# Performance work log

Measured on AMD Instinct MI355X. Metric: run time of the kernel, lower is better.

Reference implementation:

```python
"""Hybrid decoder layer with parallel head groups: macaron SwiGLU pair around a parallel
[sliding-window GQA with sinks + T5 relative bias + QK-norm | multi-scale causal pooling]
token mixer, followed by a Gemma-3n style gated per-layer input embedding.

Inputs:  x (BATCH, SEQ, D_MODEL) float32, p (DEPTH, BATCH, SEQ, PLE_DIM) float32, weights.
Output:  (BATCH, SEQ, D_MODEL).
"""
import math
import jax, jax.numpy as jnp
from jax import lax

D_MODEL = 1024
BATCH = 32
SEQ = 2048
DEPTH = 1

N_Q_HEADS = 8
N_KV_HEADS = 2
HEAD_DIM = 64
GQA_GROUP = N_Q_HEADS // N_KV_HEADS
ATTN_WIDTH = N_Q_HEADS * HEAD_DIM
KV_WIDTH = N_KV_HEADS * HEAD_DIM
WINDOW = 128
BLOCK = 128
N_BUCKETS = 32
MAX_DISTANCE = 128
POOL_WINDOWS = (2, 4, 8, 16)
N_POOL_GROUPS = len(POOL_WINDOWS)
POOL_WIDTH = D_MODEL // 2
POOL_GROUP_DIM = POOL_WIDTH // N_POOL_GROUPS
MIX_WIDTH = ATTN_WIDTH + POOL_WIDTH
IN_WIDTH = ATTN_WIDTH + 2 * KV_WIDTH + POOL_WIDTH
D_FF = 2816
MACARON_WEIGHT = 0.5
PLE_DIM = 256
EPS = 1e-6
NEG_INF = -1e30


def rms_norm(x, gain):
    xf = x.astype(jnp.float32)
    y = xf * lax.rsqrt(jnp.mean(xf * xf, axis=-1, keepdims=True) + EPS)
    return (y * gain.astype(jnp.float32)).astype(x.dtype)


def swiglu(h, w_gu, w_down):
    g, u = jnp.split(h @ w_gu, 2, axis=-1)
    return (jax.nn.silu(g) * u) @ w_down


def t5_bucket(dist):
    """Unidirectional T5 bucket of non-negative distance q - k."""
    n = jnp.maximum(dist, 0)
    max_exact = N_BUCKETS // 2
    nf = jnp.maximum(n, 1).astype(jnp.float32)
    large = max_exact + (jnp.log(nf / max_exact) / math.log(MAX_DISTANCE / max_exact)
                         * (N_BUCKETS - max_exact)).astype(jnp.int32)
    large = jnp.minimum(large, N_BUCKETS - 1)
    return jnp.where(n < max_exact, n, large)


def sliding_window_attention(q, k, v, rel_bias, sinks):
    """q (B,S,Hq,hd), k/v (B,S,Hkv,hd); banded causal window with per-head sink logit."""
    B, S = q.shape[0], q.shape[1]
    nb = S // BLOCK
    q = q.reshape(B, nb, BLOCK, N_KV_HEADS, GQA_GROUP, HEAD_DIM)
    k = k.reshape(B, nb, BLOCK, N_KV_HEADS, HEAD_DIM)
    v = v.reshape(B, nb, BLOCK, N_KV_HEADS, HEAD_DIM)
    pad = ((0, 0), (1, 0), (0, 0), (0, 0), (0, 0))
    k_ctx = jnp.concatenate([jnp.pad(k, pad)[:, :-1], k], axis=2)
    v_ctx = jnp.concatenate([jnp.pad(v, pad)[:, :-1], v], axis=2)
    scores = jnp.einsum('bnqhgd,bnkhd->bnhgqk', q, k_ctx).astype(jnp.float32)
    scores = scores * (1.0 / math.sqrt(HEAD_DIM))
    qi = jnp.arange(BLOCK)[:, None]
    kj = jnp.arange(2 * BLOCK)[None, :]
    dist = qi + BLOCK - kj
    bias = rel_bias[t5_bucket(dist)]
    bias = jnp.transpose(bias, (2, 0, 1)).reshape(
        N_KV_HEADS, GQA_GROUP, BLOCK, 2 * BLOCK).astype(jnp.float32)
    key_pos = jnp.arange(nb)[:, None, None] * BLOCK - BLOCK + kj[None]
    valid = ((dist >= 0) & (dist < WINDOW))[None] & (key_pos >= 0)
    scores = jnp.where(valid[None, :, None, None], scores + bias, NEG_INF)
    sink = jnp.broadcast_to(
        sinks.astype(jnp.float32).reshape(N_KV_HEADS, GQA_GROUP)[None, None, :, :, None, None],
        scores.shape[:-1] + (1,))
    probs = jax.nn.softmax(jnp.concatenate([scores, sink], axis=-1), axis=-1)[..., :-1]
    out = jnp.einsum('bnhgqk,bnkhd->bnqhgd', probs.astype(v.dtype), v_ctx)
    return out.reshape(B, S, ATTN_WIDTH)


def multiscale_pool(u, pool_w, pool_scale):
    """u (B,S,POOL_WIDTH): trailing mean over window w per channel group minus token,
    per-group linear map, per-channel scale."""
    B, S, _ = u.shape
    uf = u.astype(jnp.float32)
    c = jnp.pad(jnp.cumsum(uf, axis=1), ((0, 0), (1, 0), (0, 0)))
    t = jnp.arange(S)
    means = []
    for g, w in enumerate(POOL_WINDOWS):
        cg = c[..., g * POOL_GROUP_DIM:(g + 1) * POOL_GROUP_DIM]
        lo = jnp.maximum(t + 1 - w, 0)
        s = cg[:, 1:] - jnp.take(cg, lo, axis=1)
        cnt = (t + 1 - lo).astype(jnp.float32)[None, :, None]
        means.append(s / cnt)
    mean = jnp.stack(means, axis=2)
    d = (mean - uf.reshape(B, S, N_POOL_GROUPS, POOL_GROUP_DIM)).astype(u.dtype)
    y = jnp.einsum('bsgc,gcd->bsgd', d, pool_w).reshape(B, S, POOL_WIDTH)
    return y * pool_scale


def setup_inputs(seed: int = 0) -> dict:
    key = jax.random.key(seed)
    ks = jax.random.split(key, 24)
    f32 = jnp.float32

    def nrm(k, shape, scale):
        return jax.random.normal(k, shape, f32) * scale

    def gain(k, shape):
        return 1.0 + 0.05 * jax.random.normal(k, shape, f32)

    L = DEPTH
    return {
        "x": nrm(ks[0], (BATCH, SEQ, D_MODEL), 1.0),
        "p": nrm(ks[1], (DEPTH, BATCH, SEQ, PLE_DIM), 1.0),
        "ffn1_norm": gain(ks[2], (L, D_MODEL)),
        "ffn1_w_gu": nrm(ks[3], (L, D_MODEL, 2 * D_FF), D_MODEL ** -0.5),
        "ffn1_w_down": nrm(ks[4], (L, D_FF, D_MODEL), D_FF ** -0.5),
        "mix_norm": gain(ks[5], (L, D_MODEL)),
        "w_in": nrm(ks[6], (L, D_MODEL, IN_WIDTH), D_MODEL ** -0.5),
        "q_norm": gain(ks[7], (L, HEAD_DIM)),
        "k_norm": gain(ks[8], (L, HEAD_DIM)),
        "rel_bias": nrm(ks[9], (N_BUCKETS, N_Q_HEADS), 0.5),
        "sinks": nrm(ks[10], (L, N_Q_HEADS), 1.0),
        "pool_w": nrm(ks[11], (L, N_POOL_GROUPS, POOL_GROUP_DIM, POOL_GROUP_DIM), POOL_GROUP_DIM ** -0.5),
        "pool_scale": gain(ks[12], (L, POOL_WIDTH)),
        "w_out": nrm(ks[13], (L, MIX_WIDTH, D_MODEL), MIX_WIDTH ** -0.5),
        "ffn2_norm": gain(ks[14], (L, D_MODEL)),
        "ffn2_w_gu": nrm(ks[15], (L, D_MODEL, 2 * D_FF), D_MODEL ** -0.5),
        "ffn2_w_down": nrm(ks[16], (L, D_FF, D_MODEL), D_FF ** -0.5),
        "ple_norm": gain(ks[17], (L, D_MODEL)),
        "ple_w_gate": nrm(ks[18], (L, D_MODEL, D_MODEL), D_MODEL ** -0.5),
        "ple_b_gate": nrm(ks[19], (L, D_MODEL), 0.02),
        "ple_w_proj": nrm(ks[20], (L, PLE_DIM, D_MODEL), PLE_DIM ** -0.5),
        "ple_post_norm": gain(ks[21], (L, D_MODEL)),
    }


def reference(x, p, ffn1_norm, ffn1_w_gu, ffn1_w_down, mix_norm, w_in, q_norm, k_norm,
              rel_bias, sinks, pool_w, pool_scale, w_out, ffn2_norm, ffn2_w_gu, ffn2_w_down,
              ple_norm, ple_w_gate, ple_b_gate, ple_w_proj, ple_post_norm):
    B, S, _ = x.shape
    for i in range(DEPTH):
        x = x + MACARON_WEIGHT * swiglu(rms_norm(x, ffn1_norm[i]), ffn1_w_gu[i], ffn1_w_down[i])
        h = rms_norm(x, mix_norm[i])
        proj = h @ w_in[i]
        q, k, v, u = jnp.split(
            proj, [ATTN_WIDTH, ATTN_WIDTH + KV_WIDTH, ATTN_WIDTH + 2 * KV_WIDTH], axis=-1)
        q = rms_norm(q.reshape(B, S, N_Q_HEADS, HEAD_DIM), q_norm[i])
        k = rms_norm(k.reshape(B, S, N_KV_HEADS, HEAD_DIM), k_norm[i])
        v = v.reshape(B, S, N_KV_HEADS, HEAD_DIM)
        a = sliding_window_attention(q, k, v, rel_bias, sinks[i])
        m = multiscale_pool(u, pool_w[i], pool_scale[i])
        x = x + jnp.concatenate([a, m], axis=-1) @ w_out[i]
        x = x + MACARON_WEIGHT * swiglu(rms_norm(x, ffn2_norm[i]), ffn2_w_gu[i], ffn2_w_down[i])
        gate = jax.nn.sigmoid(rms_norm(x, ple_norm[i]) @ ple_w_gate[i] + ple_b_gate[i])
        e = rms_norm(p[i] @ ple_w_proj[i], ple_post_norm[i])
        x = x + gate * e
    return x
```

## Files before the change

### kernel.hip

```cpp
#include <hip/hip_runtime.h>
#include <hip/hip_cooperative_groups.h>
#include <cstdio>
#include <cstdint>
namespace cg = cooperative_groups;
#define MK_N_LAUNCHES 1
#define PG8_WGM 8
#define PH_REV 0
#define ATTN_SCHED_BAR 0
namespace pg8 {
#define PG8_LAS __attribute__((address_space(3)))
typedef unsigned short bf16_t;
typedef short bf16x8 __attribute__((ext_vector_type(8)));
typedef float f32x4 __attribute__((ext_vector_type(4)));
typedef unsigned u32x4 __attribute__((ext_vector_type(4)));
constexpr int BM = 256, BK = 64, HALF = 128, HTB = HALF * BK * 2  , STAGE_BYTES = 8 * HTB, NXCD = 8, WGM = PG8_WGM;

__host__ __device__ __forceinline__ int lds_byte(int r, int c) { const int st = (r >> 4) * 2 + (c >> 5), rr = r & 15, cc = c & 31, ob = rr * 64 + cc * 2; return st * 1024 + (ob ^ (((ob >> 9) & 1) << 5)); }
__host__ __device__ __forceinline__ void stage_rc(int b, int& R, int& C) { const int st = b / 1024, sb = b % 1024, swz = sb ^ (((sb >> 9) & 1) << 5); R = (st >> 1) * 16 + swz / 64; C = (st & 1) * 32 + (swz % 64) / 2; }
__host__ __device__ __forceinline__ int perm32(int rho) { const int n = rho >> 4, i = rho & 15; return 8 * (i >> 2) + 4 * n + (i & 3); }

struct Unit { int pm, pn; };
struct Gemm { const bf16_t* A; const bf16_t* Bt; int M, N, K; };

struct StaticOrder {
// ... 264 lines not shown
    __device__ __forceinline__ void operator()(const f32x4 (&acc)[2][2][4][2], const Unit& u, int wr, int wc, int fr, int fq) const {
        const int row0 = u.pm * 256 + wr * 64 + fr, pn = u.pn;
        const bool normed = (pn < 2) || (pn == 2 && wc < 2);
        f32x4 ggn[2][2];
        { const float* gn = (pn < 2) ? qg : kg;
#pragma unroll
          for (int bj = 0; bj < 2; ++bj)
#pragma unroll
              for (int n = 0; n < 2; ++n) ggn[bj][n] = normed ? *(const f32x4*)(gn + bj * 32 + 8 * fq + 4 * n) : (f32x4){1.f, 1.f, 1.f, 1.f}; }
        float rsv[2][4];
#pragma unroll
        for (int ai = 0; ai < 2; ++ai)
#pragma unroll
            for (int m = 0; m < 4; ++m) rsv[ai][m] = ssq[row0 + ai * 128 + m * 16];
        asm volatile("" ::: "memory");
#pragma unroll
        for (int ai = 0; ai < 2; ++ai)
#pragma unroll
            for (int m = 0; m < 4; ++m) {
                const int row = row0 + ai * 128 + m * 16;
                const float rs = rs_of(rsv[ai][m], 1.0f / D);
                f32x4 v[2][2];
#pragma unroll
                for (int bj = 0; bj < 2; ++bj)
#pragma unroll
                    for (int n = 0; n < 2; ++n) v[bj][n] = acc[ai][bj][m][n] * rs;
                if (normed) {
                    float s = (dot4(v[0][0]) + dot4(v[0][1])) + (dot4(v[1][0]) + dot4(v[1][1]));
                    s = quad_sum(s);
                    const float rq = rs_of(s, 1.0f / 64.0f);
                    const float sc = (pn < 2) ? rq * (0.125f * LOG2E) : rq;
#pragma unroll
                    for (int bj = 0; bj < 2; ++bj)
#pragma unroll
                        for (int n = 0; n < 2; ++n) v[bj][n] = v[bj][n] * ggn[bj][n] * sc;
                }
                bf16_t* p;
                if (pn < 2) p = Q + (size_t)row * 512 + (pn * 4 + wc) * 64;
                else if (pn == 2) p = (wc < 2) ? K + (size_t)row * 128 + wc * 64 : V + (size_t)row * 128 + (wc - 2) * 64;
                else p = Z + (size_t)row * 512 + (pn - 3) * 256 + wc * 64;
#pragma unroll
                for (int bj = 0; bj < 2; ++bj) *(u32x4*)(p + bj * 32 + 8 * fq) = pack8(v[bj][0], v[bj][1]);
            }
    }
};
struct EpiPP {
    static constexpr bool PERM = true, AFTER_DRAIN = false;
    bf16_t* PP; float* ssq; const float* pg;
    __device__ __forceinline__ void operator()(const f32x4 (&acc)[2][2][4][2], const Unit& u, int wr, int wc, int fr, int fq) const {
        const int row0 = u.pm * 256 + wr * 64 + fr, col0 = u.pn * 256 + wc * 32 + 8 * fq;
        f32x4 gg[2][2];
#pragma unroll
        for (int bj = 0; bj < 2; ++bj)
#pragma unroll
            for (int n = 0; n < 2; ++n) gg[bj][n] = *(const f32x4*)(pg + col0 + bj * 128 + 4 * n);
        asm volatile("" ::: "memory");
#pragma unroll
        for (int ai = 0; ai < 2; ++ai)
#pragma unroll
            for (int m = 0; m < 4; ++m) {
                const int row = row0 + ai * 128 + m * 16; float s = 0.f;
#pragma unroll
                for (int bj = 0; bj < 2; ++bj) {
                    const size_t off = (size_t)row * D + col0 + bj * 128;
                    *(u32x4*)(PP + off) = pack8(acc[ai][bj][m][0] * gg[bj][0], acc[ai][bj][m][1] * gg[bj][1]);
                    s += dot4(acc[ai][bj][m][0]) + dot4(acc[ai][bj][m][1]);
                }
                s = quad_sum(s);
                if (fq == 0) unsafeAtomicAdd(ssq + row, s);
            }
    }
};
struct EpiGate {
    static constexpr bool PERM = true, AFTER_DRAIN = false;
    float* OUT; const bf16_t* XBs; const bf16_t* PP; const float *ssq3, *ssqE, *bg;
    __device__ __forceinline__ void operator()(const f32x4 (&acc)[2][2][4][2], const Unit& u, int wr, int wc, int fr, int fq) const {
        typedef float f32x2 __attribute__((ext_vector_type(2)));
        const int row0 = u.pm * 256 + wr * 64 + fr, col0 = u.pn * 256 + wc * 32 + 8 * fq;
        f32x4 bb[2][2];
#pragma unroll
        for (int bj = 0; bj < 2; ++bj)
#pragma unroll
            for (int n = 0; n < 2; ++n) bb[bj][n] = *(const f32x4*)(bg + col0 + bj * 128 + 4 * n);
#pragma unroll
        for (int ai = 0; ai < 2; ++ai)
#pragma unroll
            for (int mp = 0; mp < 2; ++mp) {
                u32x4 xw[2][2], pw[2][2]; float s3[2], sE[2];
#pragma unroll
                for (int mm = 0; mm < 2; ++mm) {
                    const int row = row0 + ai * 128 + (2 * mp + mm) * 16; s3[mm] = ssq3[row]; sE[mm] = ssqE[row];
#pragma unroll
                    for (int bj = 0; bj < 2; ++bj) {
                        const size_t off = (size_t)row * D + col0 + bj * 128;
                        xw[mm][bj] = *(const u32x4*)(XBs + off); pw[mm][bj] = *(const u32x4*)(PP + off);
                    }
                }
                asm volatile("" ::: "memory");
#pragma unroll
                for (int mm = 0; mm < 2; ++mm) {
                    const int m = 2 * mp + mm; const float r3 = rs_of(s3[mm], 1.0f / D), rE = rs_of(sE[mm], 1.0f / D), nr3 = -r3 * LOG2E;
#pragma unroll
                    for (int bj = 0; bj < 2; ++bj) {
                        const size_t off = (size_t)(row0 + ai * 128 + m * 16) * D + col0 + bj * 128;
                        const unsigned pws[4] = {pw[mm][bj].x, pw[mm][bj].y, pw[mm][bj].z, pw[mm][bj].w}, xws[4] = {xw[mm][bj].x, xw[mm][bj].y, xw[mm][bj].z, xw[mm][bj].w};
                        f32x4 o[2];
#pragma unroll
                        for (int h = 0; h < 4; ++h) {
                            const int n = h >> 1, i0 = 2 * (h & 1);
                            const f32x2 ac = (f32x2){acc[ai][bj][m][n][i0], acc[ai][bj][m][n][i0 + 1]}, bv = (f32x2){bb[bj][n][i0], bb[bj][n][i0 + 1]};
                            const f32x2 t = ac * nr3 - bv * LOG2E; f32x2 ex; ex.x = __builtin_amdgcn_exp2f(t.x); ex.y = __builtin_amdgcn_exp2f(t.y);
                            const f32x2 dd = ex + 1.0f; f32x2 r; r.x = __builtin_amdgcn_rcpf(dd.x); r.y = __builtin_amdgcn_rcpf(dd.y);
                            const f32x2 ev = (f32x2){bflo(pws[h]), bfhi(pws[h])}, xv = (f32x2){bflo(xws[h]), bfhi(xws[h])};
                            const f32x2 ov = xv + r * (ev * rE);
                            o[n][i0] = ov.x; o[n][i0 + 1] = ov.y;
                        }
                        *(f32x4*)(OUT + off) = o[0]; *(f32x4*)(OUT + off + 4) = o[1];
                    }
                }
                asm volatile("" ::: "memory");
            }
    }
};

__device__ __forceinline__ void transpose_item(const float* W, int ldw, int K, const float* gain, bf16_t* WT, int k0, int c0, int j0, LAS float* scr, int lane) {
    float v[32];
#pragma unroll
    for (int i = 0; i < 32; ++i) { const int kk = 2 * i + (lane >> 5); v[i] = W[(size_t)(k0 + kk) * ldw + c0 + (lane & 31)]; }
#pragma unroll
    for (int i = 0; i < 32; ++i) { const int kk = 2 * i + (lane >> 5); scr[kk * 33 + (lane & 31)] = v[i]; }
    asm volatile("s_waitcnt lgkmcnt(0)" ::: "memory");
    const int c = lane & 7;
    f32x4 g0 = (f32x4){1.f, 1.f, 1.f, 1.f}, g1 = g0;
    if (gain) { g0 = *(const f32x4*)(gain + k0 + 8 * c); g1 = *(const f32x4*)(gain + k0 + 8 * c + 4); }
#pragma unroll
    for (int j = 0; j < 4; ++j) { const int n = (lane >> 3) + 8 * j; const LAS float* s = scr + (8 * c) * 33 + n;
        u32x4 o; o.x = pk2(s[0 * 33] * g0[0], s[1 * 33] * g0[1]); o.y = pk2(s[2 * 33] * g0[2], s[3 * 33] * g0[3]); o.z = pk2(s[4 * 33] * g1[0], s[5 * 33] * g1[1]); o.w = pk2(s[6 * 33] * g1[2], s[7 * 33] * g1[3]);
        *(u32x4*)(WT + (size_t)(j0 + n) * K + k0 + 8 * c) = o; }
    asm volatile("s_waitcnt lgkmcnt(0)" ::: "memory");
}
__device__ __forceinline__ int cmap_gu(int j0) { const int pn = j0 >> 8, r = j0 & 255; return ((r >> 7) ? FF : 0) + 128 * pn + (r & 127); }
__device__ __forceinline__ int cmap_win(int j0) { const int pn = j0 >> 8, r = j0 & 255; return 256 * pn + 64 * ((r & 127) >> 5) + 32 * (r >> 7); }

struct Args {
    const float* in[22]; float* out; unsigned char* ws; int ph_lo, ph_hi;
};
__device__ __forceinline__ const float* inp(const Args& a, int k) { asm volatile("" : "+s"(k)); return a.in[k]; }

__device__ __forceinline__ void prologue(const Args& a, LAS unsigned char* lds, int tid, int wave, int lane, int G) {
    unsigned char* ws = a.ws;
    LAS float* scr = (LAS float*)(lds + (wave & 3) * 16384);
    const bool xform = wave < 4;
    const int gw = blockIdx.x * 4 + (wave & 3), NGW = G * 4;
    if (xform) {
    constexpr int I_GU = (D / 64) * (NGU / 32), I_DN = (FF / 64) * (D / 32), I_WIN = (D / 64) * (768 / 32), I_SQ = (D / 64) * (D / 32), I_PR = (PLE / 64) * (D / 32);
    constexpr int NITEMS = 2 * I_GU + 2 * I_DN + I_WIN + 2 * I_SQ + I_PR;
    for (int it = gw; it < NITEMS; it += NGW) {
        int r = it;
        if (r < I_GU) { const int nb = NGU / 32, kb = r / nb, jb = r % nb; transpose_item(inp(a, 3), NGU, D, inp(a, 2), (bf16_t*)(ws + WS_WGU1), 64 * kb, cmap_gu(32 * jb), 32 * jb, scr, lane); continue; } r -= I_GU;
        if (r < I_GU) { const int nb = NGU / 32, kb = r / nb, jb = r % nb; transpose_item(inp(a, 15), NGU, D, inp(a, 14), (bf16_t*)(ws + WS_WGU2), 64 * kb, cmap_gu(32 * jb), 32 * jb, scr, lane); continue; } r -= I_GU;
        if (r < I_DN) { const int nb = D / 32, kb = r / nb, jb = r % nb; transpose_item(inp(a, 4), D, FF, nullptr, (bf16_t*)(ws + WS_WD1), 64 * kb, 32 * jb, 32 * jb, scr, lane); continue; } r -= I_DN;
        if (r < I_DN) { const int nb = D / 32, kb = r / nb, jb = r % nb; transpose_item(inp(a, 16), D, FF, nullptr, (bf16_t*)(ws + WS_WD2), 64 * kb, 32 * jb, 32 * jb, scr, lane); continue; } r -= I_DN;
        if (r < I_WIN) { const int nb = 768 / 32, kb = r / nb, jb = r % nb; transpose_item(inp(a, 6), NIN, D, inp(a, 5), (bf16_t*)(ws + WS_WIN), 64 * kb, cmap_win(32 * jb), 32 * jb, scr, lane); continue; } r -= I_WIN;
        if (r < I_SQ) { const int nb = D / 32, kb = r / nb, jb = r % nb; transpose_item(inp(a, 13), D, D, nullptr, (bf16_t*)(ws + WS_WOUT), 64 * kb, 32 * jb, 32 * jb, scr, lane); continue; } r -= I_SQ;
        if (r < I_SQ) { const int nb = D / 32, kb = r / nb, jb = r % nb; transpose_item(inp(a, 18), D, D, inp(a, 17), (bf16_t*)(ws + WS_WG), 64 * kb, 32 * jb, 32 * jb, scr, lane); continue; } r -= I_SQ;
        { const int nb = D / 32, kb = r / nb, jb = r % nb; transpose_item(inp(a, 20), D, PLE, nullptr, (bf16_t*)(ws + WS_WP), 64 * kb, 32 * jb, 32 * jb, scr, lane); }
    }
    {
        const float* w_in = inp(a, 6); const float* pool_w = inp(a, 11); const float* pscale = inp(a, 12); const float* mg = inp(a, 5);
        bf16_t* WT = (bf16_t*)(ws + WS_WIN);
        for (int it = gw; it < 4 * 128; it += NGW) {
            const int g = it >> 7, k0 = (it & 127) * 8;
            const float* pw = pool_w + g * 16384 + 2 * lane; const float* wr = w_in + (size_t)k0 * NIN + 768 + 128 * g;
            typedef float f32x2 __attribute__((ext_vector_type(2)));
            float acc[8][2];
#pragma unroll
            for (int r = 0; r < 8; ++r) { acc[r][0] = 0.f; acc[r][1] = 0.f; }
#pragma unroll 2
            for (int c = 0; c < 128; c += 4) {
                f32x2 p[4];
#pragma unroll
                for (int cc = 0; cc < 4; ++cc) p[cc] = *(const f32x2*)(pw + (c + cc) * 128);
#pragma unroll
                for (int r = 0; r < 8; ++r) {
                    const f32x4 wv = *(const f32x4*)(wr + (size_t)r * NIN + c);
#pragma unroll
                    for (int cc = 0; cc < 4; ++cc) { acc[r][0] += wv[cc] * p[cc].x; acc[r][1] += wv[cc] * p[cc].y; }
                }
            }
            const f32x4 m0 = *(const f32x4*)(mg + k0), m1 = *(const f32x4*)(mg + k0 + 4);
#pragma unroll
            for (int e = 0; e < 2; ++e) {
                const int zc = g * 128 + 2 * lane + e; const int j = 256 * (3 + (zc >> 8)) + 128 * ((zc & 63) >> 5) + 32 * ((zc & 255) >> 6) + (zc & 31);
                const float sc = pscale[zc];
                u32x4 o; o.x = pk2(acc[0][e] * m0[0] * sc, acc[1][e] * m0[1] * sc); o.y = pk2(acc[2][e] * m0[2] * sc, acc[3][e] * m0[3] * sc);
                o.z = pk2(acc[4][e] * m1[0] * sc, acc[5][e] * m1[1] * sc); o.w = pk2(acc[6][e] * m1[2] * sc, acc[7][e] * m1[3] * sc);
                *(u32x4*)(WT + (size_t)j * D + k0) = o;
            }
        }
    }
    } else {
    {
        const float* x = inp(a, 0); bf16_t* XB = (bf16_t*)(ws + WS_XB); float* ssq0 = (float*)(ws + WS_SSQ);
        for (int m = gw; m < M; m += 4 * NGW) {
            f32x4 v[4][4]; float sq[4];
#pragma unroll
            for (int r = 0; r < 4; ++r) { const int mr = m + r * NGW; const f32x4* xr = (const f32x4*)(x + (size_t)(mr < M ? mr : m) * D) + lane;
#pragma unroll
                for (int j = 0; j < 4; ++j) v[r][j] = xr[64 * j]; }
#pragma unroll
            for (int r = 0; r < 4; ++r) { float s = 0.f;
#pragma unroll
                for (int j = 0; j < 4; ++j) s += dot4(v[r][j]);
                sq[r] = wave_sum(s); }
#pragma unroll
            for (int r = 0; r < 4; ++r) { const int mr = m + r * NGW;
                if (mr < M) { u32x2* o8 = (u32x2*)(XB + (size_t)mr * D) + lane;
#pragma unroll
                    for (int j = 0; j < 4; ++j) { u32x2 w; w.x = cvt_pk_bf16(v[r][j][0], v[r][j][1]); w.y = cvt_pk_bf16(v[r][j][2], v[r][j][3]); o8[64 * j] = w; }
                    if (lane == 0) ssq0[mr] = sq[r]; } }
        }
    }
    {
        const float* p = inp(a, 1); bf16_t* PB = (bf16_t*)(ws + WS_PB);
        for (int m = gw; m < M; m += 8 * NGW) {
            f32x4 v[8];
#pragma unroll
            for (int r = 0; r < 8; ++r) { const int mr = m + r * NGW; v[r] = *((const f32x4*)(p + (size_t)(mr < M ? mr : m) * PLE) + lane); }
#pragma unroll
            for (int r = 0; r < 8; ++r) { const int mr = m + r * NGW; if (mr < M) { u32x2 w; w.x = cvt_pk_bf16(v[r][0], v[r][1]); w.y = cvt_pk_bf16(v[r][2], v[r][3]); *((u32x2*)(PB + (size_t)mr * PLE) + lane) = w; } }
        }
    }
    }
    {
        float* z = (float*)(ws + WS_SSQ) + M;
        for (int i = blockIdx.x * 512 + tid; i < 4 * M; i += G * 512) z[i] = 0.f;
    }
}

struct AttnRegs { u32x4 k[4], v[4]; };
__device__ __forceinline__ void attn_load(AttnRegs& R, const bf16_t* Q, const bf16_t* Kg, const bf16_t* Vg, int unit, int tid, int wave, int lane) {
    const int b = unit >> 5, kvh = (unit >> 4) & 1, nb = unit & 15;
    const size_t rowq0 = (size_t)b * SEQ + (size_t)nb * 128;
    const long rowk0 = (long)b * SEQ + (long)(nb - 1) * 128;
#pragma unroll
    for (int it = 0; it < 4; ++it) {
        const int idx = tid + 512 * it, key = idx & 255, ch = idx >> 8;
        R.k[it] = (u32x4){0u, 0u, 0u, 0u}; R.v[it] = (u32x4){0u, 0u, 0u, 0u};
        if (nb > 0 || key >= 128) { const size_t g = (size_t)(rowk0 + key) * 128 + kvh * 64 + ch * 8; R.k[it] = *(const u32x4*)(Kg + g); R.v[it] = *(const u32x4*)(Vg + g); }
    }
}
__device__ __forceinline__ void attn_phase(LAS unsigned char* lds, const bf16_t* Q, const bf16_t* Kg, const bf16_t* Vg, const float* rel_bias, const float* sinks, bf16_t* MIX,
                                           int tid, int wave, int lane, int G) {
    LAS bf16_t* Ks = (LAS bf16_t*)(lds + ATT_K_OFF); LAS bf16_t* Vt = (LAS bf16_t*)(lds + ATT_V_OFF); LAS float* Bt = (LAS float*)(lds + ATT_B_OFF);
    constexpr int NUNIT = BATCH * 32;
    const bool grp_ = (G == 256);
    int unit = grp_ ? 128 * ((int)blockIdx.x & 7) + ((int)blockIdx.x >> 3) : (int)blockIdx.x;
    const int ustep = grp_ ? 32 : G;
    const int nun = grp_ ? 4 : (unit < NUNIT ? (NUNIT - 1 - unit) / G + 1 : 0);
    if (nun <= 0) return;
    AttnRegs R; attn_load(R, Q, Kg, Vg, unit, tid, wave, lane);
    bf16x8 qf[4][2];
#define ATTN_LOAD_Q(un) do { const int b_ = (un) >> 5, kvh_ = ((un) >> 4) & 1, nb_ = (un) & 15; const size_t rq_ = (size_t)b_ * SEQ + (size_t)nb_ * 128; const int head_ = kvh_ * 4 + (wave >> 1); \
        _Pragma("unroll") for (int rt = 0; rt < 4; ++rt) { const bf16_t* qp = Q + (rq_ + (wave & 1) * 64 + rt * 16 + (lane & 15)) * 512 + head_ * 64 + 8 * (lane >> 4); \
            qf[rt][0] = *(const bf16x8*)qp; qf[rt][1] = *(const bf16x8*)(qp + 32); } } while (0)
    ATTN_LOAD_Q(unit);
    int kvh_cur = -1; float sinkl = 0.f; float bm[9][4];
#pragma unroll
    for (int tt = 0; tt < 9; ++tt)
#pragma unroll
        for (int i = 0; i < 4; ++i) bm[tt][i] = 0.f;
    for (int it_ = 0; it_ < nun; ++it_, unit += ustep) {
        const int b = unit >> 5, kvh = (unit >> 4) & 1, nb = unit & 15;
        const size_t rowq0 = (size_t)b * SEQ + (size_t)nb * 128;
        const bool newtab = (kvh != kvh_cur);
#pragma unroll
        for (int it = 0; it < 4; ++it) {
            const int idx = tid + 512 * it, key = idx & 255, ch = idx >> 8;
            *(LAS u32x4*)(Ks + key * KS_STRIDE + ch * 8) = R.k[it];
            LAS bf16_t* vp = Vt + (ch * 8) * VT_STRIDE + key; const u32x4 vv = R.v[it];
            vp[0 * VT_STRIDE] = (bf16_t)(vv.x & 0xffffu); vp[1 * VT_STRIDE] = (bf16_t)(vv.x >> 16);
            vp[2 * VT_STRIDE] = (bf16_t)(vv.y & 0xffffu); vp[3 * VT_STRIDE] = (bf16_t)(vv.y >> 16);
            vp[4 * VT_STRIDE] = (bf16_t)(vv.z & 0xffffu); vp[5 * VT_STRIDE] = (bf16_t)(vv.z >> 16);
            vp[6 * VT_STRIDE] = (bf16_t)(vv.w & 0xffffu); vp[7 * VT_STRIDE] = (bf16_t)(vv.w >> 16);
        }
        if (newtab) {
            const int g = tid >> 7, dist = tid & 127;
            int bucket = dist;
            if (dist >= 16) { int lg = 16 + (int)(logf((float)dist / 16.0f) / logf(8.0f) * 16.0f); bucket = lg < 31 ? lg : 31; }
            Bt[tid] = rel_bias[bucket * 8 + kvh * 4 + g] * LOG2E;
        }
        __syncthreads();
        if (it_ + 1 < nun) attn_load(R, Q, Kg, Vg, unit + ustep, tid, wave, lane);
        const int g = wave >> 1, head = kvh * 4 + g, fr = lane & 15, fq = lane >> 4;
        if (newtab) {
            kvh_cur = kvh; sinkl = sinks[head] * LOG2E;
#pragma unroll
            for (int tt = 0; tt < 9; ++tt)
#pragma unroll
                for (int i = 0; i < 4; ++i) { const int dist = fr + 128 - 16 * tt - 4 * fq - i; bm[tt][i] = (dist >= 0 && dist < 128) ? Bt[g * 128 + (dist & 127)] : -1e30f; }
        }
#pragma unroll
        for (int rt = 0; rt < 4; ++rt) {
            const int q0 = (wave & 1) * 64 + rt * 16, jt0 = q0 >> 4;
            f32x4 S[9];
#pragma unroll
            for (int tt = 0; tt < 9; ++tt) {
                const LAS bf16_t* kp = Ks + (16 * (jt0 + tt) + fr) * KS_STRIDE + 8 * fq;
                const bf16x8 k0 = *(const LAS bf16x8*)kp, k1 = *(const LAS bf16x8*)(kp + 32);
                f32x4 s = __builtin_amdgcn_mfma_f32_16x16x32_bf16(k0, qf[rt][0], (f32x4){0.f, 0.f, 0.f, 0.f}, 0, 0, 0);
                S[tt] = __builtin_amdgcn_mfma_f32_16x16x32_bf16(k1, qf[rt][1], s, 0, 0, 0);
            }
            float mx = sinkl;
#pragma unroll
            for (int tt = 0; tt < 9; ++tt) {
                const bool dead = (nb == 0) && (jt0 + tt < 8);
#pragma unroll
                for (int i = 0; i < 4; ++i) {
                    const float sv = dead ? -1e30f : S[tt][i] + bm[tt][i];
                    S[tt][i] = sv; mx = fmaxf(mx, sv);
                }
            }
            mx = fmaxf(mx, __shfl_xor(mx, 16)); mx = fmaxf(mx, __shfl_xor(mx, 32));
            float l = 0.f;
#pragma unroll
            for (int tt = 0; tt < 9; ++tt)
#pragma unroll
                for (int i = 0; i < 4; ++i) { const float p = __builtin_amdgcn_exp2f(S[tt][i] - mx); S[tt][i] = p; l += p; }
            l = quad_sum(l) + __builtin_amdgcn_exp2f(sinkl - mx);
            f32x4 O[4];
#pragma unroll
            for (int dt = 0; dt < 4; ++dt) O[dt] = (f32x4){0.f, 0.f, 0.f, 0.f};
#pragma unroll
            for (int pp = 0; pp < 5; ++pp) {
                const int t0 = 2 * pp, t1 = (2 * pp + 1 < 9) ? 2 * pp + 1 : 8;
                u32x4 pw; pw.x = cvt_pk_bf16(S[t0][0], S[t0][1]); pw.y = cvt_pk_bf16(S[t0][2], S[t0][3]);
                if (pp < 4) { pw.z = cvt_pk_bf16(S[t1][0], S[t1][1]); pw.w = cvt_pk_bf16(S[t1][2], S[t1][3]); } else { pw.z = 0u; pw.w = 0u; }
                const bf16x8 pf = __builtin_bit_cast(bf16x8, pw);
#pragma unroll
                for (int dt = 0; dt < 4; ++dt) {
                    const LAS bf16_t* vp = Vt + (16 * dt + fr) * VT_STRIDE + 16 * (jt0 + t0) + 4 * fq;
                    const u32x2 lo = *(const LAS u32x2*)vp; u32x2 hi = (u32x2){0u, 0u};
                    if (pp < 4) hi = *(const LAS u32x2*)(vp + 16);
                    const u32x4 vw = (u32x4){lo.x, lo.y, hi.x, hi.y};
                    O[dt] = __builtin_amdgcn_mfma_f32_16x16x32_bf16(__builtin_bit_cast(bf16x8, vw), pf, O[dt], 0, 0, 0);
                }
            }
            const float inv = 1.0f / l;
            bf16_t* op = MIX + (rowq0 + q0 + fr) * (size_t)D + head * 64 + 4 * fq;
#pragma unroll
            for (int dt = 0; dt < 4; ++dt) { u32x2 w; w.x = cvt_pk_bf16(O[dt][0] * inv, O[dt][1] * inv); w.y = cvt_pk_bf16(O[dt][2] * inv, O[dt][3] * inv); *(u32x2*)(op + 16 * dt) = w; }
#if ATTN_SCHED_BAR
            __builtin_amdgcn_sched_barrier(0);
#endif
        }
        if (it_ + 1 < nun) ATTN_LOAD_Q(unit + ustep);
        __syncthreads();
    }
#undef ATTN_LOAD_Q
}

__device__ __forceinline__ void pool_phase(const bf16_t* Z, bf16_t* MIX, int wave, int lane, int G) {
    asm volatile("" : "+v"(lane));
    const int w = 2 << (lane >> 4);
    const int vb_ = (G == 256) ? (((int)blockIdx.x & 7) * 32 + ((int)blockIdx.x >> 3)) : (int)blockIdx.x;
    for (int seg = vb_ * 8 + wave; seg < M / 32; seg += G * 8) {
        const size_t row0 = (size_t)seg * 32; const int t0 = (int)(row0 & (SEQ - 1));
        const bf16_t* zp = Z + row0 * 512 + lane * 8;
        bf16_t* mp = MIX + row0 * D + 512 + lane * 8;
        float s[8];
#pragma unroll
        for (int e = 0; e < 8; ++e) s[e] = 0.f;
#pragma unroll
        for (int j = 1; j <= 16; ++j) {
            if (j <= w && t0 - j >= 0) {
                const u32x4 z = *(const u32x4*)(zp - (size_t)j * 512);
                s[0] += bflo(z.x); s[1] += bfhi(z.x); s[2] += bflo(z.y); s[3] += bfhi(z.y); s[4] += bflo(z.z); s[5] += bfhi(z.z); s[6] += bflo(z.w); s[7] += bfhi(z.w);
            }
        }
        for (int t8 = 0; t8 < 32; t8 += 8) {
            u32x4 zcv[8], zov[8];
#pragma unroll
            for (int j = 0; j < 8; ++j) {
                const int tt = t8 + j;
                zcv[j] = *(const u32x4*)(zp + (size_t)tt * 512);
                zov[j] = (u32x4){0u, 0u, 0u, 0u};
                if (t0 + tt - w >= 0) zov[j] = *(const u32x4*)(zp + ((long)tt - w) * 512);
            }
            asm volatile("" ::: "memory");
#pragma unroll
            for (int j = 0; j < 8; ++j) {
                const int tt = t8 + j; const u32x4 zc = zcv[j], zo = zov[j];
                const float c0 = bflo(zc.x), c1 = bfhi(zc.x), c2 = bflo(zc.y), c3 = bfhi(zc.y), c4 = bflo(zc.z), c5 = bfhi(zc.z), c6 = bflo(zc.w), c7 = bfhi(zc.w);
                s[0] += c0 - bflo(zo.x); s[1] += c1 - bfhi(zo.x); s[2] += c2 - bflo(zo.y); s[3] += c3 - bfhi(zo.y);
                s[4] += c4 - bflo(zo.z); s[5] += c5 - bfhi(zo.z); s[6] += c6 - bflo(zo.w); s[7] += c7 - bfhi(zo.w);
                const int cnt = (t0 + tt + 1 < w) ? t0 + tt + 1 : w; const float inv = 1.0f / (float)cnt;
                f32x4 o0, o1;
                o0[0] = s[0] * inv - c0; o0[1] = s[1] * inv - c1; o0[2] = s[2] * inv - c2; o0[3] = s[3] * inv - c3;
                o1[0] = s[4] * inv - c4; o1[1] = s[5] * inv - c5; o1[2] = s[6] * inv - c6; o1[3] = s[7] * inv - c7;
                *(u32x4*)(mp + (size_t)tt * D) = pack8(o0, o1);
            }
            asm volatile("" ::: "memory");
        }
    }
}

#define XB_TMO      128
#define XB_XCNT(j)  (256  + 64 * (j))
#define XB_XSUB(j)  (1280 + 64 * (j))
#define XB_XGEN(j)  (2304 + 64 * (j))
#define XB_TOP      3328
#define XB_TOPGEN   3392
#define XCD_BAR_WORDS 3456
#define XB_SPIN_CAP (1u << 18)

__device__ __forceinline__ unsigned xb_ld(unsigned* p)              { return __hip_atomic_load(p, __ATOMIC_RELAXED, __HIP_MEMORY_SCOPE_AGENT); }
__device__ __forceinline__ unsigned xb_add(unsigned* p, unsigned v) { return __hip_atomic_fetch_add(p, v, __ATOMIC_RELAXED, __HIP_MEMORY_SCOPE_AGENT); }
__device__ __forceinline__ unsigned xb_xcc_id() { return (unsigned)__builtin_amdgcn_s_getreg((3 << 11) | 20) & 0xFu; }
#define XB_SPIN(cond, bar) do { unsigned _sp = 0; while (cond) { __builtin_amdgcn_s_sleep(1); \
    if ((++_sp & 255u) == 0u) { if (xb_ld(&(bar)[XB_TMO])) break; if (_sp > XB_SPIN_CAP) { atomicAdd(&(bar)[XB_TMO], 1u); break; } } } } while (0)

struct XcdBarrier {
    unsigned* bar; unsigned x;
    volatile LAS unsigned* st;
};

__device__ __forceinline__ XcdBarrier xcd_barrier_post(unsigned* bar, volatile LAS unsigned* st) {
    XcdBarrier b; b.bar = bar; b.x = xb_xcc_id(); b.st = st;
    if (threadIdx.x == 0) (void)xb_add(&bar[XB_XCNT(b.x)], 1u);
    return b;
}
__device__ __forceinline__ void xcd_barrier_complete(unsigned* bar, unsigned x, unsigned& nloc, unsigned& nx) {
    const unsigned G = gridDim.x * gridDim.y * gridDim.z;
    unsigned sum, cnt, mine, sp = 0u;
    for (;;) {
        sum = 0u; cnt = 0u; mine = 0u;
#pragma unroll
        for (unsigned j = 0; j < 16; ++j) { const unsigned c = xb_ld(&bar[XB_XCNT(j)]); sum += c; cnt += (c > 0u) ? 1u : 0u; mine = (j == x) ? c : mine; }
        if (sum == G) break;
        __builtin_amdgcn_s_sleep(1);
        if ((++sp & 255u) == 0u) { if (xb_ld(&bar[XB_TMO])) break; if (sp > XB_SPIN_CAP) { atomicAdd(&bar[XB_TMO], 1u); break; } }
    }
    nloc = mine > 0u ? mine : 1u; nx = cnt > 0u ? cnt : 1u;
}

__device__ __forceinline__ void xcd_barrier(const XcdBarrier& b) {
    asm volatile("s_waitcnt vmcnt(0)" ::: "memory");
    __syncthreads();
    if (threadIdx.x == 0) {
        unsigned* bar = b.bar;
        __builtin_amdgcn_s_waitcnt(0);
        unsigned nloc = b.st[0], nx = b.st[1];
        if (nloc == 0u) { xcd_barrier_complete(bar, b.x, nloc, nx); b.st[0] = nloc; b.st[1] = nx; }
        const unsigned old = xb_add(&bar[XB_XSUB(b.x)], 1u);
        const unsigned gen = old / nloc;
        if (old + 1u == (gen + 1u) * nloc) {
            __builtin_amdgcn_fence(__ATOMIC_RELEASE, "agent");
            asm volatile("s_waitcnt vmcnt(0)" ::: "memory");
            const unsigned og = xb_add(&bar[XB_TOP], 1u);
            const unsigned tg = og / nx;
            if (og + 1u == (tg + 1u) * nx) xb_add(&bar[XB_TOPGEN], 1u);
            else XB_SPIN(xb_ld(&bar[XB_TOPGEN]) == tg, bar);
            __builtin_amdgcn_fence(__ATOMIC_ACQUIRE, "agent");
            xb_add(&bar[XB_XGEN(b.x)], 1u);
            asm volatile("s_waitcnt vmcnt(0)" ::: "memory");
        } else {
            XB_SPIN(xb_ld(&bar[XB_XGEN(b.x)]) == gen, bar);
            __builtin_amdgcn_fence(__ATOMIC_ACQUIRE, "agent");
            asm volatile("s_waitcnt vmcnt(0)" ::: "memory");
        }
    }
    __syncthreads();
}

__device__ __forceinline__ void group_barrier(unsigned* bar) {
    asm volatile("s_waitcnt vmcnt(0)" ::: "memory");
    __syncthreads();
    if (threadIdx.x == 0) {
        unsigned* cnt = bar + 16 * (blockIdx.x & 7u);
        __builtin_amdgcn_fence(__ATOMIC_RELEASE, "agent");
        asm volatile("s_waitcnt vmcnt(0)" ::: "memory");
        const unsigned old = xb_add(cnt, 1u), target = (old / 32u + 1u) * 32u;
        unsigned sp = 0u;
        while (xb_ld(cnt) < target) { __builtin_amdgcn_s_sleep(1); if (++sp > (1u << 22)) break; }
        __builtin_amdgcn_fence(__ATOMIC_ACQUIRE, "agent");
        asm volatile("s_waitcnt vmcnt(0)" ::: "memory");
    }
    __syncthreads();
}
__global__ void __launch_bounds__(512, 2) mega_fwd(Args a) {
    __builtin_assume(__builtin_amdgcn_workitem_id_y() == 0); __builtin_assume(__builtin_amdgcn_workitem_id_z() == 0);
    extern __shared__ __attribute__((aligned(16))) unsigned char lds_raw[];
    LAS unsigned char* lds = (LAS unsigned char*)lds_raw;
    const int tid = threadIdx.x, lane = tid & 63, wave = __builtin_amdgcn_readfirstlane(tid >> 6), G = gridDim.x;
    unsigned char* ws = a.ws;
    const int lo = a.ph_lo, hi = a.ph_hi;
#ifndef PH_MASK
#define PH_MASK 0x1ff
#endif
#define IN(k) (((PH_MASK >> (k)) & 1) && lo <= (k) && (k) < hi)
#ifndef REPEAT_MASK
#define REPEAT_MASK 0
#endif
#define NREP(k) (((REPEAT_MASK >> (k)) & 1) ? 2 : 1)
    { volatile LAS unsigned* bst0 = (volatile LAS unsigned*)(lds + LDS_MISC_OFF); if (tid < 4) bst0[tid] = 0u; }
    __syncthreads();
    (void)xcd_barrier_post((unsigned*)(ws + WS_BAR), (volatile LAS unsigned*)(lds + LDS_MISC_OFF));
    if (hi > 2 * NPHASE) cg::this_grid().sync();
#ifndef GROUP_BAR
#define GROUP_BAR 1
#endif
#define GSYNC(k) do { if (IN(k) && IN((k) + 1)) { if (GROUP_BAR && (k) > 0 && G == 256) { group_barrier((unsigned*)(ws + WS_BAR)); } else { XcdBarrier bar_; bar_.bar = (unsigned*)(ws + WS_BAR); bar_.x = xb_xcc_id(); bar_.st = (volatile LAS unsigned*)(lds + LDS_MISC_OFF); xcd_barrier(bar_); } } } while (0)
    float* ssq = (float*)(ws + WS_SSQ);
    bf16_t* XB = (bf16_t*)(ws + WS_XB); bf16_t* HB = (bf16_t*)(ws + WS_H);
    bf16_t* QB = (bf16_t*)(ws + WS_Q); bf16_t* KB = (bf16_t*)(ws + WS_K); bf16_t* VB = (bf16_t*)(ws + WS_V); bf16_t* ZB = (bf16_t*)(ws + WS_Z);
    bf16_t* MIX = (bf16_t*)(ws + WS_MIX); bf16_t* PP = (bf16_t*)(ws + WS_PP); bf16_t* PB = (bf16_t*)(ws + WS_PB);

    if (IN(0)) { for (int rep = 0; rep < NREP(0); ++rep) { prologue(a, lds, tid, wave, lane, G); if (rep + 1 < NREP(0)) __syncthreads(); } }
    GSYNC(0);
    if (IN(1)) {
        for (int rep = 0; rep < NREP(1); ++rep)
        { pg8::Gemm g{XB, (const bf16_t*)(ws + WS_WGU1), M, NGU, D}; pg8::StaticOrder S; S.init(M, NGU, G, (int)blockIdx.x);
          EpiGU E{HB, ssq}; pg8::gemm_phase<EpiGU, pg8::StaticOrder, GEMM_ALIGN, GEMM_SP2>(lds, g, S, E); }
    }
    GSYNC(1);
    if (IN(2)) {
        pg8::Gemm g{HB, (const bf16_t*)(ws + WS_WD1), M, D, FF}; pg8::StaticOrder S; S.init(M, D, G, (int)blockIdx.x, PH_REV);
        EpiRes<false> E{nullptr, XB, XB, ssq + (size_t)M, 0.5f}; pg8::gemm_phase<EpiRes<false>, pg8::StaticOrder, GEMM_ALIGN, GEMM_SP2>(lds, g, S, E);
    }
    GSYNC(2);
    if (IN(3)) for (int rep = 0; rep < NREP(3); ++rep) {
        pg8::Gemm g{XB, (const bf16_t*)(ws + WS_WIN), M, NIN, D}; pg8::StaticOrder S; S.init(M, NIN, G, (int)blockIdx.x);
        EpiWin E{QB, KB, VB, ZB, ssq + (size_t)M, inp(a, 7), inp(a, 8)}; pg8::gemm_phase<EpiWin, pg8::StaticOrder, GEMM_ALIGN, GEMM_SP2>(lds, g, S, E);
    }
    GSYNC(3);
#ifndef REP_ATTN
#define REP_ATTN 1
#endif
#ifndef REP_POOL
#define REP_POOL 1
#endif
    if (IN(4)) {
        for (int rep = 0; rep < REP_ATTN; ++rep) attn_phase(lds, QB, KB, VB, inp(a, 9), inp(a, 10), MIX, tid, wave, lane, G);
        for (int rep = 0; rep < REP_POOL; ++rep) pool_phase(ZB, MIX, wave, lane, G);
    }
    GSYNC(4);
    if (IN(5)) {
        pg8::Gemm g{MIX, (const bf16_t*)(ws + WS_WOUT), M, D, D}; pg8::StaticOrder S; S.init(M, D, G, (int)blockIdx.x);
        EpiRes<false> E{nullptr, XB, XB, ssq + 2 * (size_t)M, 1.0f}; pg8::gemm_phase<EpiRes<false>, pg8::StaticOrder, GEMM_ALIGN, GEMM_SP2>(lds, g, S, E);
    }
    GSYNC(5);
#ifndef HOT_PROBE
#define HOT_PROBE 0
#endif
#ifndef NOSTORE_PROBE
#define NOSTORE_PROBE 0
#endif
    if (IN(6)) for (int rep = 0; rep < (HOT_PROBE ? 2 : NREP(6)); ++rep) {
        pg8::Gemm g{XB, (const bf16_t*)(ws + WS_WGU2), M, NGU, D}; pg8::StaticOrder S; S.init(M, NGU, G, (int)blockIdx.x, PH_REV); if (HOT_PROBE == 1 && rep == 1) S.hot = 22;
        if (HOT_PROBE == 2) {
            if (rep == 0) { g.M = M / 2; g.N = NGU / 2; g.K = 2 * D; S.init(M / 2, NGU / 2, G, (int)blockIdx.x, 0); }
            else { XcdBarrier bar_; bar_.bar = (unsigned*)(ws + WS_BAR); bar_.x = xb_xcc_id(); bar_.st = (volatile LAS unsigned*)(lds + LDS_MISC_OFF); xcd_barrier(bar_); }
        }
        EpiGU E{HB, ssq + 2 * (size_t)M}; if (NOSTORE_PROBE && rep == 1) E.nostore = 1;
        pg8::gemm_phase<EpiGU, pg8::StaticOrder, GEMM_ALIGN, GEMM_SP2>(lds, g, S, E);
    }
    GSYNC(6);
    if (IN(7)) {
        pg8::Gemm g{HB, (const bf16_t*)(ws + WS_WD2), M, D, FF}; pg8::StaticOrder S; S.init(M, D, G, (int)blockIdx.x);
        EpiRes<false> E{nullptr, XB, XB, ssq + 3 * (size_t)M, 0.5f}; pg8::gemm_phase<EpiRes<false>, pg8::StaticOrder, GEMM_ALIGN, GEMM_SP2>(lds, g, S, E);
        { pg8::Gemm g{PB, (const bf16_t*)(ws + WS_WP), M, D, PLE}; pg8::StaticOrder S; S.init(M, D, G, (int)blockIdx.x);
          EpiPP E{PP, ssq + 4 * (size_t)M, inp(a, 21)}; pg8::gemm_phase<EpiPP, pg8::StaticOrder, GEMM_ALIGN, GEMM_SP2>(lds, g, S, E); }
    }
    GSYNC(7);
#ifndef KPROBE
#define KPROBE 0
#endif
    if (IN(8)) for (int rep = (KPROBE ? 0 : 1); rep < 2; ++rep) {
        pg8::Gemm g{XB, (const bf16_t*)(ws + WS_WG), M, D, D}; pg8::StaticOrder S; S.init(M, D, G, (int)blockIdx.x, PH_REV);
        if (KPROBE && rep == 0) { S.hot = 8; if (KPROBE == 2) { g.A = HB; g.Bt = (const bf16_t*)(ws + WS_WD2); g.K = FF; } }
        EpiGate E{a.out, XB, PP, ssq + 3 * (size_t)M, ssq + 4 * (size_t)M, inp(a, 19)}; pg8::gemm_phase<EpiGate, pg8::StaticOrder, GEMM_ALIGN, GEMM_SP2>(lds, g, S, E);
    }
#undef IN
#undef GSYNC
}

extern "C" void kernel_launch(void* const* d_in, const int* in_sizes, int n_in, void* d_out, int out_size, void* d_ws, size_t ws_size, hipStream_t stream) {
    static int grid = 0;
    if (grid == 0) {
        if (n_in != 22 || out_size != M * D || ws_size < WS_END) { fprintf(stderr, "kernel_launch: unexpected shapes (n_in %d, out %d, ws %zu)\n", n_in, out_size, ws_size); grid = -1; return; }
        int dev = 0, cus = 0, per_cu = 0;
        (void)hipGetDevice(&dev); (void)hipDeviceGetAttribute(&cus, hipDeviceAttributeMultiprocessorCount, dev);
        if (hipFuncSetAttribute((const void*)mega_fwd, hipFuncAttributeMaxDynamicSharedMemorySize, LDS_BYTES) != hipSuccess) { fprintf(stderr, "kernel_launch: hipFuncSetAttribute failed\n"); grid = -1; return; }
        if (hipOccupancyMaxActiveBlocksPerMultiprocessor(&per_cu, (const void*)mega_fwd, 512, LDS_BYTES) != hipSuccess || per_cu < 1) per_cu = 1;
        (void)hipGetLastError();
// ... 21 lines not shown
```

Measured before the change: 2.667 ms.

## Drop grouped XCD barriers and mapping; double-buffer gate epilogue loads

Removes the per-XCD group barrier so all phase syncs use the full XCD barrier. Attention and pooling work now uses a plain blockIdx stride instead of the XCD-grouped mapping, with attention optionally walked in reverse under PH_REV. The gated-embedding epilogue is restructured to prefetch the next row-block's residual and PLE values while computing the current one, to hide load latency. The change gives up the locality and lighter synchronisation of the grouped scheme, which may add barrier cost.

```diff
diff --git a/kernel.hip b/kernel.hip
--- a/kernel.hip
+++ b/kernel.hip
@@ -370,44 +370,36 @@
         for (int bj = 0; bj < 2; ++bj)
 #pragma unroll
             for (int n = 0; n < 2; ++n) bb[bj][n] = *(const f32x4*)(bg + col0 + bj * 128 + 4 * n);
-#pragma unroll
-        for (int ai = 0; ai < 2; ++ai)
-#pragma unroll
-            for (int mp = 0; mp < 2; ++mp) {
-                u32x4 xw[2][2], pw[2][2]; float s3[2], sE[2];
-#pragma unroll
-                for (int mm = 0; mm < 2; ++mm) {
-                    const int row = row0 + ai * 128 + (2 * mp + mm) * 16; s3[mm] = ssq3[row]; sE[mm] = ssqE[row];
-#pragma unroll
-                    for (int bj = 0; bj < 2; ++bj) {
-                        const size_t off = (size_t)row * D + col0 + bj * 128;
-                        xw[mm][bj] = *(const u32x4*)(XBs + off); pw[mm][bj] = *(const u32x4*)(PP + off);
-                    }
+        u32x4 xw[2][2], pw[2][2]; float s3[2], sE[2];
+#define EG_LOAD(buf, b) do { const int row = row0 + ((b) >> 2) * 128 + ((b) & 3) * 16; s3[buf] = ssq3[row]; sE[buf] = ssqE[row]; \
+            _Pragma("unroll") for (int bj = 0; bj < 2; ++bj) { const size_t off = (size_t)row * D + col0 + bj * 128; xw[buf][bj] = *(const u32x4*)(XBs + off); pw[buf][bj] = *(const u32x4*)(PP + off); } } while (0)
+        EG_LOAD(0, 0);
+#pragma unroll
+        for (int b = 0; b < 8; ++b) {
+            const int cb = b & 1, ai = b >> 2, m = b & 3;
+            if (b + 1 < 8) { if (cb == 0) EG_LOAD(1, b + 1); else EG_LOAD(0, b + 1); }
+            asm volatile("" ::: "memory");
+            const float r3 = rs_of(s3[cb], 1.0f / D), rE = rs_of(sE[cb], 1.0f / D), nr3 = -r3 * LOG2E;
+#pragma unroll
+            for (int bj = 0; bj < 2; ++bj) {
+                const size_t off = (size_t)(row0 + ai * 128 + m * 16) * D + col0 + bj * 128;
+                const unsigned pws[4] = {pw[cb][bj].x, pw[cb][bj].y, pw[cb][bj].z, pw[cb][bj].w}, xws[4] = {xw[cb][bj].x, xw[cb][bj].y, xw[cb][bj].z, xw[cb][bj].w};
+                f32x4 o[2];
+#pragma unroll
+                for (int h = 0; h < 4; ++h) {
+                    const int n = h >> 1, i0 = 2 * (h & 1);
+                    const f32x2 ac = (f32x2){acc[ai][bj][m][n][i0], acc[ai][bj][m][n][i0 + 1]}, bv = (f32x2){bb[bj][n][i0], bb[bj][n][i0 + 1]};
+                    const f32x2 t = ac * nr3 - bv * LOG2E; f32x2 ex; ex.x = __builtin_amdgcn_exp2f(t.x); ex.y = __builtin_amdgcn_exp2f(t.y);
+                    const f32x2 dd = ex + 1.0f; f32x2 r; r.x = __builtin_amdgcn_rcpf(dd.x); r.y = __builtin_amdgcn_rcpf(dd.y);
+                    const f32x2 ev = (f32x2){bflo(pws[h]), bfhi(pws[h])}, xv = (f32x2){bflo(xws[h]), bfhi(xws[h])};
+                    const f32x2 ov = xv + r * (ev * rE);
+                    o[n][i0] = ov.x; o[n][i0 + 1] = ov.y;
                 }
-                asm volatile("" ::: "memory");
-#pragma unroll
-                for (int mm = 0; mm < 2; ++mm) {
-                    const int m = 2 * mp + mm; const float r3 = rs_of(s3[mm], 1.0f / D), rE = rs_of(sE[mm], 1.0f / D), nr3 = -r3 * LOG2E;
-#pragma unroll
-                    for (int bj = 0; bj < 2; ++bj) {
-                        const size_t off = (size_t)(row0 + ai * 128 + m * 16) * D + col0 + bj * 128;
-                        const unsigned pws[4] = {pw[mm][bj].x, pw[mm][bj].y, pw[mm][bj].z, pw[mm][bj].w}, xws[4] = {xw[mm][bj].x, xw[mm][bj].y, xw[mm][bj].z, xw[mm][bj].w};
-                        f32x4 o[2];
-#pragma unroll
-                        for (int h = 0; h < 4; ++h) {
-                            const int n = h >> 1, i0 = 2 * (h & 1);
-                            const f32x2 ac = (f32x2){acc[ai][bj][m][n][i0], acc[ai][bj][m][n][i0 + 1]}, bv = (f32x2){bb[bj][n][i0], bb[bj][n][i0 + 1]};
-                            const f32x2 t = ac * nr3 - bv * LOG2E; f32x2 ex; ex.x = __builtin_amdgcn_exp2f(t.x); ex.y = __builtin_amdgcn_exp2f(t.y);
-                            const f32x2 dd = ex + 1.0f; f32x2 r; r.x = __builtin_amdgcn_rcpf(dd.x); r.y = __builtin_amdgcn_rcpf(dd.y);
-                            const f32x2 ev = (f32x2){bflo(pws[h]), bfhi(pws[h])}, xv = (f32x2){bflo(xws[h]), bfhi(xws[h])};
-                            const f32x2 ov = xv + r * (ev * rE);
-                            o[n][i0] = ov.x; o[n][i0 + 1] = ov.y;
-                        }
-                        *(f32x4*)(OUT + off) = o[0]; *(f32x4*)(OUT + off + 4) = o[1];
-                    }
-                }
-                asm volatile("" ::: "memory");
-            }
+                *(f32x4*)(OUT + off) = o[0]; *(f32x4*)(OUT + off + 4) = o[1];
+            }
+            asm volatile("" ::: "memory");
+        }
+#undef EG_LOAD
     }
 };
 
@@ -542,11 +534,10 @@
                                            int tid, int wave, int lane, int G) {
     LAS bf16_t* Ks = (LAS bf16_t*)(lds + ATT_K_OFF); LAS bf16_t* Vt = (LAS bf16_t*)(lds + ATT_V_OFF); LAS float* Bt = (LAS float*)(lds + ATT_B_OFF);
     constexpr int NUNIT = BATCH * 32;
-    const bool grp_ = (G == 256);
-    int unit = grp_ ? 128 * ((int)blockIdx.x & 7) + ((int)blockIdx.x >> 3) : (int)blockIdx.x;
-    const int ustep = grp_ ? 32 : G;
-    const int nun = grp_ ? 4 : (unit < NUNIT ? (NUNIT - 1 - unit) / G + 1 : 0);
-    if (nun <= 0) return;
+    const int nr_ = (NUNIT % G == 0 && PH_REV) ? NUNIT / G : 0;
+    int unit = nr_ ? (int)blockIdx.x + (nr_ - 1) * G : (int)blockIdx.x;
+    const int ustep = nr_ ? -G : G;
+    if (unit >= NUNIT) return;
     AttnRegs R; attn_load(R, Q, Kg, Vg, unit, tid, wave, lane);
     bf16x8 qf[4][2];
 #define ATTN_LOAD_Q(un) do { const int b_ = (un) >> 5, kvh_ = ((un) >> 4) & 1, nb_ = (un) & 15; const size_t rq_ = (size_t)b_ * SEQ + (size_t)nb_ * 128; const int head_ = kvh_ * 4 + (wave >> 1); \
@@ -558,7 +549,7 @@
     for (int tt = 0; tt < 9; ++tt)
 #pragma unroll
         for (int i = 0; i < 4; ++i) bm[tt][i] = 0.f;
-    for (int it_ = 0; it_ < nun; ++it_, unit += ustep) {
+    for (; unit >= 0 && unit < NUNIT; unit += ustep) {
         const int b = unit >> 5, kvh = (unit >> 4) & 1, nb = unit & 15;
         const size_t rowq0 = (size_t)b * SEQ + (size_t)nb * 128;
         const bool newtab = (kvh != kvh_cur);
@@ -579,7 +570,7 @@
             Bt[tid] = rel_bias[bucket * 8 + kvh * 4 + g] * LOG2E;
         }
         __syncthreads();
-        if (it_ + 1 < nun) attn_load(R, Q, Kg, Vg, unit + ustep, tid, wave, lane);
+        if (unit + ustep >= 0 && unit + ustep < NUNIT) attn_load(R, Q, Kg, Vg, unit + ustep, tid, wave, lane);
         const int g = wave >> 1, head = kvh * 4 + g, fr = lane & 15, fq = lane >> 4;
         if (newtab) {
             kvh_cur = kvh; sinkl = sinks[head] * LOG2E;
@@ -642,7 +633,7 @@
             __builtin_amdgcn_sched_barrier(0);
 #endif
         }
-        if (it_ + 1 < nun) ATTN_LOAD_Q(unit + ustep);
+        if (unit + ustep >= 0 && unit + ustep < NUNIT) ATTN_LOAD_Q(unit + ustep);
         __syncthreads();
     }
 #undef ATTN_LOAD_Q
@@ -651,8 +642,7 @@
 __device__ __forceinline__ void pool_phase(const bf16_t* Z, bf16_t* MIX, int wave, int lane, int G) {
     asm volatile("" : "+v"(lane));
     const int w = 2 << (lane >> 4);
-    const int vb_ = (G == 256) ? (((int)blockIdx.x & 7) * 32 + ((int)blockIdx.x >> 3)) : (int)blockIdx.x;
-    for (int seg = vb_ * 8 + wave; seg < M / 32; seg += G * 8) {
+    for (int seg = blockIdx.x * 8 + wave; seg < M / 32; seg += G * 8) {
         const size_t row0 = (size_t)seg * 32; const int t0 = (int)(row0 & (SEQ - 1));
         const bf16_t* zp = Z + row0 * 512 + lane * 8;
         bf16_t* mp = MIX + row0 * D + 512 + lane * 8;
@@ -761,21 +751,6 @@
     __syncthreads();
 }
 
-__device__ __forceinline__ void group_barrier(unsigned* bar) {
-    asm volatile("s_waitcnt vmcnt(0)" ::: "memory");
-    __syncthreads();
-    if (threadIdx.x == 0) {
-        unsigned* cnt = bar + 16 * (blockIdx.x & 7u);
-        __builtin_amdgcn_fence(__ATOMIC_RELEASE, "agent");
-        asm volatile("s_waitcnt vmcnt(0)" ::: "memory");
-        const unsigned old = xb_add(cnt, 1u), target = (old / 32u + 1u) * 32u;
-        unsigned sp = 0u;
-        while (xb_ld(cnt) < target) { __builtin_amdgcn_s_sleep(1); if (++sp > (1u << 22)) break; }
-        __builtin_amdgcn_fence(__ATOMIC_ACQUIRE, "agent");
-        asm volatile("s_waitcnt vmcnt(0)" ::: "memory");
-    }
-    __syncthreads();
-}
 __global__ void __launch_bounds__(512, 2) mega_fwd(Args a) {
     __builtin_assume(__builtin_amdgcn_workitem_id_y() == 0); __builtin_assume(__builtin_amdgcn_workitem_id_z() == 0);
     extern __shared__ __attribute__((aligned(16))) unsigned char lds_raw[];
@@ -795,10 +770,7 @@
     __syncthreads();
     (void)xcd_barrier_post((unsigned*)(ws + WS_BAR), (volatile LAS unsigned*)(lds + LDS_MISC_OFF));
     if (hi > 2 * NPHASE) cg::this_grid().sync();
-#ifndef GROUP_BAR
-#define GROUP_BAR 1
-#endif
-#define GSYNC(k) do { if (IN(k) && IN((k) + 1)) { if (GROUP_BAR && (k) > 0 && G == 256) { group_barrier((unsigned*)(ws + WS_BAR)); } else { XcdBarrier bar_; bar_.bar = (unsigned*)(ws + WS_BAR); bar_.x = xb_xcc_id(); bar_.st = (volatile LAS unsigned*)(lds + LDS_MISC_OFF); xcd_barrier(bar_); } } } while (0)
+#define GSYNC(k) do { if (IN(k) && IN((k) + 1)) { XcdBarrier bar_; bar_.bar = (unsigned*)(ws + WS_BAR); bar_.x = xb_xcc_id(); bar_.st = (volatile LAS unsigned*)(lds + LDS_MISC_OFF); xcd_barrier(bar_); } } while (0)
     float* ssq = (float*)(ws + WS_SSQ);
     bf16_t* XB = (bf16_t*)(ws + WS_XB); bf16_t* HB = (bf16_t*)(ws + WS_H);
     bf16_t* QB = (bf16_t*)(ws + WS_Q); bf16_t* KB = (bf16_t*)(ws + WS_K); bf16_t* VB = (bf16_t*)(ws + WS_V); bf16_t* ZB = (bf16_t*)(ws + WS_Z);
```

Measured after the change: 2.636 ms, median of 2. Within noise of the previous version (-1.2%).
